# Kernel optimization log

Hardware: AMD Instinct MI355X
Metric: run time of the kernel (lower is better)

The kernel has to match this reference:

```python
import math
import jax, jax.numpy as jnp
from jax import lax
import numpy as np


D_MODEL = 1024
BATCH = 8
SEQ = 4096
DEPTH = 2

GRID_W = 64
CTX_LEN = 256
N_MIXERS = 4
GROUP_WIDTH = D_MODEL // N_MIXERS
MIX_WIDTH = N_MIXERS * GROUP_WIDTH
Q_BLOCK = 128
CHUNK = 128
ROPE_THETA = 10000.0
NORM_EPS = 1e-6
FFN_RES = 0.5
D_FF = ((8 * D_MODEL // 3 + 127) // 128) * 128
N_MOD = 9

A_HEADS = 4
A_V_DIM = GROUP_WIDTH // A_HEADS
A_QK_DIM = A_V_DIM // 2
B_HEADS = 4
B_KV_HEADS = 2
B_HEAD_DIM = GROUP_WIDTH // B_HEADS
C_GROUPS = 4
C_GROUP_DIM = GROUP_WIDTH // C_GROUPS
D_HEADS = 4
D_V_DIM = GROUP_WIDTH // D_HEADS
D_NOPE_DIM = D_V_DIM
D_ROPE_DIM = D_V_DIM // 2
D_Q_RANK = D_MODEL // 4
D_KV_RANK = D_MODEL // 8

IN_SIZES = (A_HEADS * 2 * A_QK_DIM, A_HEADS * 2 * A_QK_DIM, A_HEADS * A_V_DIM,
            B_HEADS * B_HEAD_DIM, B_KV_HEADS * B_HEAD_DIM, B_KV_HEADS * B_HEAD_DIM,
            GROUP_WIDTH, GROUP_WIDTH,
            D_Q_RANK, D_KV_RANK, D_ROPE_DIM)
IN_WIDTH = (2 * A_HEADS * 2 * A_QK_DIM + A_HEADS * A_V_DIM + B_HEADS * B_HEAD_DIM
            + 2 * B_KV_HEADS * B_HEAD_DIM + 2 * GROUP_WIDTH + D_Q_RANK + D_KV_RANK + D_ROPE_DIM)


def rms_norm(x, g):
    xf = x.astype(jnp.float32)
    y = xf * lax.rsqrt(jnp.mean(xf * xf, axis=-1, keepdims=True) + NORM_EPS)
    return (y * g.astype(jnp.float32)).astype(x.dtype)


def layer_norm(x, g, b):
    xf = x.astype(jnp.float32)
    mu = jnp.mean(xf, axis=-1, keepdims=True)
    xc = xf - mu
    y = xc * lax.rsqrt(jnp.mean(xc * xc, axis=-1, keepdims=True) + NORM_EPS)
    return (y * g.astype(jnp.float32) + b.astype(jnp.float32)).astype(x.dtype)


def split_cols(p, sizes):
    idx = [int(i) for i in np.cumsum(sizes)[:-1]]
    return jnp.split(p, idx, axis=-1)


def swiglu(h, w1, w2):
    g, u = jnp.split(h @ w1, 2, axis=-1)
    return (jax.nn.silu(g) * u) @ w2


def lambda_init(layer_idx):
    return 0.8 - 0.6 * math.exp(-0.3 * layer_idx)


def axial_rope_tables(n_rows, rot_dim):
    rows = jnp.repeat(jnp.arange(n_rows, dtype=jnp.float32), GRID_W)
    cols = jnp.tile(jnp.arange(GRID_W, dtype=jnp.float32), n_rows)
    axis_dim = rot_dim // 2
    inv_freq = ROPE_THETA ** (-jnp.arange(0, axis_dim, 2, dtype=jnp.float32) / axis_dim)
    ang_r = rows[:, None] * inv_freq[None, :]
    ang_c = cols[:, None] * inv_freq[None, :]
    return (jnp.cos(ang_r), jnp.sin(ang_r), jnp.cos(ang_c), jnp.sin(ang_c))


def apply_rope_axis(x, cos, sin):
    half = x.shape[-1] // 2
    shp = (1, x.shape[1]) + (1,) * (x.ndim - 3) + (half,)
    cos = cos.reshape(shp)
    sin = sin.reshape(shp)
    xf = x.astype(jnp.float32)
    x1, x2 = xf[..., :half], xf[..., half:]
    return jnp.concatenate([x1 * cos - x2 * sin, x2 * cos + x1 * sin], axis=-1).astype(x.dtype)


def apply_rope_2d(x, tabs):
    cr, sr, cc, sc = tabs
    a = x.shape[-1] // 2
    return jnp.concatenate([apply_rope_axis(x[..., :a], cr, sr),
                            apply_rope_axis(x[..., a:], cc, sc)], axis=-1)


def sweep_query_blocks(fn, q):
    b, s = q.shape[:2]
    nb = s // Q_BLOCK
    qb = jnp.moveaxis(q.reshape((b, nb, Q_BLOCK) + q.shape[2:]), 1, 0)
    out = jnp.moveaxis(lax.map(fn, qb), 0, 1)
    return out.reshape((b, s) + out.shape[3:])


def diff_core(q, k, v, lam, scale):
    s = jnp.einsum('bqhmd,bkhmd->bhmqk', q, k).astype(jnp.float32) * scale
    p = jax.nn.softmax(s, axis=-1)
    w = p[:, :, 0] - lam * p[:, :, 1]
    return jnp.einsum('bhqk,bkhd->bqhd', w.astype(v.dtype), v)


def gqa_core(q, k, v, scale):
    s = jnp.einsum('bqhgd,bkhd->bhgqk', q, k).astype(jnp.float32) * scale
    p = jax.nn.softmax(s, axis=-1).astype(v.dtype)
    return jnp.einsum('bhgqk,bkhd->bqhgd', p, v)


def diff_attention_group(pc, pl, lam_vecs, g_subln, lam_init, rope, need_ctx):
    def heads(q, k, v):
        b, s = q.shape[:2]
        return (q.reshape(b, s, A_HEADS, 2, A_QK_DIM), k.reshape(b, s, A_HEADS, 2, A_QK_DIM),
                v.reshape(b, s, A_HEADS, A_V_DIM))
    qc, kc, vc = heads(*pc)
    ql, kl, vl = heads(*pl)
    ql = apply_rope_2d(ql, rope)
    kl = apply_rope_2d(kl, rope)
    lv = lam_vecs.astype(jnp.float32)
    lam = jnp.exp(jnp.sum(lv[0] * lv[1])) - jnp.exp(jnp.sum(lv[2] * lv[3])) + lam_init
    scale = A_QK_DIM ** -0.5
    k_all = jnp.concatenate([kc, kl], axis=1)
    v_all = jnp.concatenate([vc, vl], axis=1)
    o_lat = sweep_query_blocks(lambda qb: diff_core(qb, k_all, v_all, lam, scale), ql)

    def finish(o):
        b, s = o.shape[:2]
        return (rms_norm(o, g_subln) * (1.0 - lam_init)).reshape(b, s, A_HEADS * A_V_DIM)
    o_ctx = finish(diff_core(qc, kc, vc, lam, scale)) if need_ctx else None
    return o_ctx, finish(o_lat)


def gqa_group(pc, pl, g_qn, g_kn, rope, need_ctx):
    def heads(q, k, v):
        b, s = q.shape[:2]
        q = rms_norm(q.reshape(b, s, B_HEADS, B_HEAD_DIM), g_qn)
        k = rms_norm(k.reshape(b, s, B_KV_HEADS, B_HEAD_DIM), g_kn)
        return q, k, v.reshape(b, s, B_KV_HEADS, B_HEAD_DIM)
    qc, kc, vc = heads(*pc)
    ql, kl, vl = heads(*pl)
    ql = apply_rope_2d(ql, rope)
    kl = apply_rope_2d(kl, rope)
    n_rep = B_HEADS // B_KV_HEADS

    def group(q):
        return q.reshape(q.shape[:2] + (B_KV_HEADS, n_rep, B_HEAD_DIM))

    def flat(o):
        return o.reshape(o.shape[:2] + (B_HEADS * B_HEAD_DIM,))
    scale = B_HEAD_DIM ** -0.5
    k_all = jnp.concatenate([kc, kl], axis=1)
    v_all = jnp.concatenate([vc, vl], axis=1)
    o_lat = sweep_query_blocks(lambda qb: gqa_core(qb, k_all, v_all, scale), group(ql))
    o_ctx = flat(gqa_core(group(qc), kc, vc, scale)) if need_ctx else None
    return o_ctx, flat(o_lat)


def chunk_gmlp(u, v, w_sp, b_sp, ln_g, ln_b):
    u = jax.nn.gelu(u)
    v = layer_norm(jax.nn.gelu(v), ln_g, ln_b)
    b, s, _ = v.shape
    vr = v.reshape(b, s // CHUNK, CHUNK, C_GROUPS, C_GROUP_DIM)
    mixed = jnp.einsum('gpq,bnqgc->bnpgc', w_sp, vr) + b_sp.T[None, None, :, :, None]
    return u * mixed.reshape(b, s, C_GROUPS * C_GROUP_DIM)


def mla_group(pc, pl, g_qa, w_uq, g_kva, w_ukv, rope, need_ctx):
    def expand(cq, ckv, kr):
        b, s = cq.shape[:2]
        q = (rms_norm(cq, g_qa) @ w_uq).reshape(b, s, D_HEADS, D_NOPE_DIM + D_ROPE_DIM)
        kv = (rms_norm(ckv, g_kva) @ w_ukv).reshape(b, s, D_HEADS, D_NOPE_DIM + D_V_DIM)
        return (q[..., :D_NOPE_DIM], q[..., D_NOPE_DIM:], kv[..., :D_NOPE_DIM],
                kv[..., D_NOPE_DIM:], kr[:, :, None, :])

    def assemble(qn, qr, kn, kr):
        q = jnp.concatenate([qn, qr], axis=-1)[:, :, :, None, :]
        k = jnp.concatenate([kn, jnp.broadcast_to(kr, kn.shape[:3] + (D_ROPE_DIM,))], axis=-1)
        return q, k
    qn_c, qr_c, kn_c, v_c, kr_c = expand(*pc)
    qn_l, qr_l, kn_l, v_l, kr_l = expand(*pl)
    qr_l = apply_rope_2d(qr_l, rope)
    kr_l = apply_rope_2d(kr_l, rope)
    q_c, k_c = assemble(qn_c, qr_c, kn_c, kr_c)
    q_l, k_l = assemble(qn_l, qr_l, kn_l, kr_l)
    scale = (D_NOPE_DIM + D_ROPE_DIM) ** -0.5

    def flat(o):
        return o.reshape(o.shape[:2] + (D_HEADS * D_V_DIM,))
    k_all = jnp.concatenate([k_c, k_l], axis=1)
    v_all = jnp.concatenate([v_c, v_l], axis=1)
    o_lat = sweep_query_blocks(lambda qb: gqa_core(qb, k_all, v_all, scale), q_l)
    o_ctx = flat(gqa_core(q_c, k_c, v_c, scale)) if need_ctx else None
    return o_ctx, flat(o_lat)


def trunk_layer(x_ctx, x_lat, mod_ctx, mod_lat, params, ropes, lam_init, need_ctx):
    (g_pre, g_post, w_ffn1_in, w_ffn1_out, w_ffn2_in, w_ffn2_out, w_in, w_out,
     lam_vecs, g_subln, g_qnorm, g_knorm, w_spatial, b_spatial, ln_g, ln_b,
     g_q_a, w_uq, g_kv_a, w_ukv) = params
    rope_a, rope_b, rope_d = ropes

    def mod(m, i):
        return m[:, i, None, :]

    def pre(xs, m, j):
        return rms_norm(xs, g_pre[j]) * (1.0 + mod(m, 3 * j + 1)) + mod(m, 3 * j)

    def post(xs, y, m, j, w):
        return xs + w * mod(m, 3 * j + 2) * rms_norm(y, g_post[j])

    x_ctx = post(x_ctx, swiglu(pre(x_ctx, mod_ctx, 0), w_ffn1_in, w_ffn1_out), mod_ctx, 0, FFN_RES)
    x_lat = post(x_lat, swiglu(pre(x_lat, mod_lat, 0), w_ffn1_in, w_ffn1_out), mod_lat, 0, FFN_RES)

    pc = split_cols(pre(x_ctx, mod_ctx, 1) @ w_in, IN_SIZES)
    pl = split_cols(pre(x_lat, mod_lat, 1) @ w_in, IN_SIZES)
    a_c, a_l = diff_attention_group(pc[0:3], pl[0:3], lam_vecs, g_subln, lam_init, rope_a, need_ctx)
    b_c, b_l = gqa_group(pc[3:6], pl[3:6], g_qnorm, g_knorm, rope_b, need_ctx)
    c_l = chunk_gmlp(pl[6], pl[7], w_spatial, b_spatial, ln_g, ln_b)
    d_c, d_l = mla_group(pc[8:11], pl[8:11], g_q_a, w_uq, g_kv_a, w_ukv, rope_d, need_ctx)
    y_lat = jnp.concatenate([a_l, b_l, c_l, d_l], axis=-1) @ w_out
    x_lat = post(x_lat, y_lat, mod_lat, 1, 1.0)

    x_lat = post(x_lat, swiglu(pre(x_lat, mod_lat, 2), w_ffn2_in, w_ffn2_out), mod_lat, 2, FFN_RES)

    if need_ctx:
        c_c = chunk_gmlp(pc[6], pc[7], w_spatial, b_spatial, ln_g, ln_b)
        y_ctx = jnp.concatenate([a_c, b_c, c_c, d_c], axis=-1) @ w_out
        x_ctx = post(x_ctx, y_ctx, mod_ctx, 1, 1.0)
        x_ctx = post(x_ctx, swiglu(pre(x_ctx, mod_ctx, 2), w_ffn2_in, w_ffn2_out), mod_ctx, 2, FFN_RES)
    return x_ctx, x_lat


def setup_inputs(seed: int = 0) -> dict:
    key = jax.random.key(seed)
    ks = jax.random.split(key, 26)
    f32 = jnp.float32
    L = DEPTH

    def nrm(k, shape, s):
        return jax.random.normal(k, shape, f32) * s

    def gain(k, shape):
        return 1.0 + 0.05 * jax.random.normal(k, shape, f32)
    return {
# ... rest of the reference not shown
```

## Files before the change

### kernel.hip

```cpp
#include <hip/hip_runtime.h>
#include <hip/hip_cooperative_groups.h>
#include <stdint.h>
#include <cstdio>
namespace cg = cooperative_groups;

#ifndef MULTI_LAUNCH
#define MULTI_LAUNCH 0
#endif

typedef unsigned short bf16_t;
using bf16x8 = __attribute__((ext_vector_type(8))) short;
using f32x16 = __attribute__((ext_vector_type(16))) float;
using u32x4 = __attribute__((ext_vector_type(4))) unsigned;
using u32x2 = __attribute__((ext_vector_type(2))) unsigned;

#define DI __device__ __forceinline__
#define MFMA32(a, b, c) __builtin_amdgcn_mfma_f32_32x32x16_bf16((a), (b), (c), 0, 0, 0)

constexpr int NT = 4352;
constexpr int NB = 8;
constexpr int MROWS = NB * NT;
constexpr int DM = 1024;
constexpr int DFF = 2816;
constexpr int NIN = 2304;
// ... 517 lines not shown
    __builtin_amdgcn_s_setprio(0);                                                                     \
  } while (0)
#define G8_WAIT_V(n) asm volatile("s_waitcnt vmcnt(" #n ")" ::: "memory")
#define G8_WAIT_L(n) asm volatile("s_waitcnt lgkmcnt(" #n ")" ::: "memory")
#define G8_BAR __builtin_amdgcn_s_barrier()
#define G8_SCHED __builtin_amdgcn_sched_barrier(0)

DI void gemm8_mainloop(const bf16_t* __restrict__ A, int lda, const bf16_t* __restrict__ Bt, int ldb, int K,
                       __attribute__((address_space(3))) char* smem, f32x4 (&acc)[2][2][4][2]) {
  const int tid = otid();
  const int wid = tid >> 6, lane = tid & 63, wr = wid >> 2, wc = wid & 3, fr = lane & 15, fq = lane >> 4;
  int r0, c0, r1, c1;
  stage_rc8(tid * 16, r0, c0);
  stage_rc8(tid * 16 + 8192, r1, c1);
  const int ga0 = r0 * lda + c0, ga1 = r1 * lda + c1, gb0 = r0 * ldb + c0, gb1 = r1 * ldb + c1;
#pragma unroll
  for (int a = 0; a < 2; ++a)
#pragma unroll
    for (int b = 0; b < 2; ++b)
#pragma unroll
      for (int m = 0; m < 4; ++m)
#pragma unroll
        for (int n = 0; n < 2; ++n) acc[a][b][m][n] = (f32x4){0.f, 0.f, 0.f, 0.f};
  bf16x8 At[4][2], B0[2][2], B1[2][2];
  const int nt = K >> 6;
  G8_WAIT_V(0);
  G8_STAGE(G8_SB(0, 0), Bt, gb0, gb1, ldb, 0, 0);
  G8_STAGE(G8_SA(0, 0), A, ga0, ga1, lda, 0, 0);
  G8_STAGE(G8_SB(0, 1), Bt, gb0, gb1, ldb, 128, 0);
  G8_STAGE(G8_SA(0, 1), A, ga0, ga1, lda, 128, 0);
  if (wr == 1) G8_BAR;
  G8_WAIT_V(4); G8_BAR;
  G8_STAGE(G8_SB(1, 0), Bt, gb0, gb1, ldb, 0, 1);
  G8_STAGE(G8_SA(1, 0), A, ga0, ga1, lda, 0, 1);
  G8_STAGE(G8_SB(1, 1), Bt, gb0, gb1, ldb, 128, 1);
  G8_WAIT_V(6); G8_BAR;
#pragma unroll 1
  for (int t = 0; t < nt - 2; t += 2) {
    G8_LDB(B0, 0, 0); G8_SCHED; G8_LDA(At, 0, 0); G8_STAGE(G8_SA(1, 1), A, ga0, ga1, lda, 128, t + 1);
    G8_WAIT_L(8); G8_BAR; G8_WAIT_L(0); G8_MMA(0, 0, At, B0); G8_BAR; G8_SCHED;
    G8_LDB(B1, 0, 1); G8_STAGE(G8_SB(0, 0), Bt, gb0, gb1, ldb, 0, t + 2);
    G8_BAR; G8_WAIT_L(0); G8_MMA(0, 1, At, B1); G8_BAR;
    G8_LDA(At, 0, 1); G8_STAGE(G8_SA(0, 0), A, ga0, ga1, lda, 0, t + 2);
    G8_BAR; G8_WAIT_L(0); G8_MMA(1, 0, At, B0); G8_BAR; G8_SCHED;
    G8_STAGE(G8_SB(0, 1), Bt, gb0, gb1, ldb, 128, t + 2);
    G8_WAIT_V(6); G8_BAR; G8_MMA(1, 1, At, B1); G8_BAR;
    G8_LDB(B0, 1, 0); G8_SCHED; G8_LDA(At, 1, 0); G8_STAGE(G8_SA(0, 1), A, ga0, ga1, lda, 128, t + 2);
    G8_WAIT_L(8); G8_BAR; G8_WAIT_L(0); G8_MMA(0, 0, At, B0); G8_BAR; G8_SCHED;
    G8_LDB(B1, 1, 1); G8_STAGE(G8_SB(1, 0), Bt, gb0, gb1, ldb, 0, t + 3);
    G8_BAR; G8_WAIT_L(0); G8_MMA(0, 1, At, B1); G8_BAR;
    G8_LDA(At, 1, 1); G8_STAGE(G8_SA(1, 0), A, ga0, ga1, lda, 0, t + 3);
    G8_BAR; G8_WAIT_L(0); G8_MMA(1, 0, At, B0); G8_BAR; G8_SCHED;
    G8_STAGE(G8_SB(1, 1), Bt, gb0, gb1, ldb, 128, t + 3);
    G8_WAIT_V(6); G8_BAR; G8_MMA(1, 1, At, B1); G8_BAR;
  }
  {
    G8_LDB(B0, 0, 0); G8_LDA(At, 0, 0); G8_STAGE(G8_SA(1, 1), A, ga0, ga1, lda, 128, nt - 1);
    G8_BAR; G8_WAIT_L(0); G8_MMA(0, 0, At, B0); G8_BAR;
    G8_LDB(B1, 0, 1); G8_BAR; G8_WAIT_L(0); G8_MMA(0, 1, At, B1); G8_BAR;
    G8_LDA(At, 0, 1); G8_WAIT_V(4); G8_BAR; G8_WAIT_L(0); G8_MMA(1, 0, At, B0); G8_MMA(1, 1, At, B1); G8_BAR;
  }
  {
    G8_LDB(B0, 1, 0); G8_LDA(At, 1, 0); G8_WAIT_V(2); G8_BAR; G8_WAIT_L(0); G8_MMA(0, 0, At, B0); G8_BAR;
    G8_LDB(B1, 1, 1); G8_WAIT_V(0); G8_BAR; G8_WAIT_L(0); G8_MMA(0, 1, At, B1); G8_BAR;
    G8_LDA(At, 1, 1); G8_BAR; G8_WAIT_L(0); G8_MMA(1, 0, At, B0); G8_MMA(1, 1, At, B1); G8_BAR;
  }
  if (wr == 0) G8_BAR;
}

DI void gemm8_tile(const Params& p, char* smem_g, int mode, const bf16_t* A, int lda, const bf16_t* Bt, int K, int rt,
                   int ct) {
  f32x4 acc[2][2][4][2];
  const int row0 = rt * 256, col0 = ct * 256;
  gemm8_mainloop(A + (size_t)row0 * lda, lda, Bt + (size_t)col0 * K, K, K,
                 (__attribute__((address_space(3))) char*)smem_g, acc);
  const int tid = otid();
  const int wid = tid >> 6, lane = tid & 63, wr = wid >> 2, wc = wid & 3, fr = lane & 15, fq = lane >> 4;
  const int b = row0 / NT;
  const int rw = row0 + wr * 64 + fq * 4;
  if (mode == EPI_SWIGLU) {
    bf16_t* act = p.r1;
#pragma unroll
    for (int ai = 0; ai < 2; ++ai)
#pragma unroll
      for (int m = 0; m < 4; ++m)
#pragma unroll
        for (int n = 0; n < 2; ++n)
#pragma unroll
          for (int j = 0; j < 4; ++j) {
            float g = acc[ai][0][m][n][j], u = acc[ai][1][m][n][j];
            act[(size_t)(rw + ai * 128 + m * 16 + j) * DFF + ct * 128 + wc * 32 + n * 16 + fr] = f2bf(silu(g) * u);
          }
  } else if (mode == EPI_Y) {
    bf16_t* y = p.r2;
#pragma unroll
    for (int ai = 0; ai < 2; ++ai)
#pragma unroll
      for (int bj = 0; bj < 2; ++bj)
#pragma unroll
        for (int m = 0; m < 4; ++m)
#pragma unroll
          for (int n = 0; n < 2; ++n)
#pragma unroll
            for (int j = 0; j < 4; ++j)
              y[(size_t)(rw + ai * 128 + m * 16 + j) * DM + col0 + bj * 128 + wc * 32 + n * 16 + fr] =
                  f2bf(acc[ai][bj][m][n][j]);
  } else {
    const int tw16 = row0 - b * NT + wr * 64 + (((fq & 1) << 1) | (fq >> 1)) * 4;
#pragma unroll
    for (int bj = 0; bj < 2; ++bj) {
      const int cb = col0 + bj * 128 + wc * 32;
      const bool isAv = (cb >= 512 && cb < 768);
      const bool isBv = (cb >= 1152 && cb < 1280);
      if (isAv || isBv) {
        bf16_t* vt;
        if (isAv) vt = p.r2 + VAT_OFF + (size_t)((b * 4 + (cb - 512) / 64) * 64 + (cb & 32)) * NT;
        else vt = p.r2 + VBT_OFF + (size_t)((b * 2 + (cb - 1152) / 64) * 64 + (cb & 32)) * NT;
#pragma unroll
        for (int ai = 0; ai < 2; ++ai)
#pragma unroll
          for (int m = 0; m < 4; ++m)
#pragma unroll
            for (int n = 0; n < 2; ++n) {
              u32x2 o;
              o[0] = pack2(acc[ai][bj][m][n][0], acc[ai][bj][m][n][1]);
              o[1] = pack2(acc[ai][bj][m][n][2], acc[ai][bj][m][n][3]);
              *(u32x2*)(vt + (size_t)(n * 16 + fr) * NT + tw16 + ai * 128 + m * 16) = o;
            }
      } else {
        bf16_t* pp = p.r1;
#pragma unroll
        for (int ai = 0; ai < 2; ++ai)
#pragma unroll
          for (int m = 0; m < 4; ++m)
#pragma unroll
            for (int n = 0; n < 2; ++n)
#pragma unroll
              for (int j = 0; j < 4; ++j)
                pp[(size_t)(rw + ai * 128 + m * 16 + j) * NIN + cb + n * 16 + fr] = f2bf(acc[ai][bj][m][n][j]);
      }
    }
  }
}

DI int xcd_vb(int bid, int nblk) {
  if (nblk & 7) return bid;
  return (bid & 7) * (nblk >> 3) + (bid >> 3);
}

DI void phase_gemm(const Params& p, char* smem, int bid, int nblk, int mode, int layer, const bf16_t* A, int lda,
                           const bf16_t* Bt, int K, int nct, bool lat_only) {
  const int nrt = lat_only ? 128 : 136;
  const int total = nrt * nct;
  for (int t = xcd_vb(bid, nblk); t < total; t += nblk) {
    int rti = t / nct, ct = t - rti * nct;
    int rt = lat_only ? lat_tile(rti) : rti;
    gemm8_tile(p, smem, mode, A, lda, Bt, K, rt, ct);
  }
}

DI void phase_rowprep(const Params& p, int bid, int nblk, int l) {
  const int tid = otid(); const int lane = tid & 63, w = tid >> 6;
  const int gw = bid * 8 + w, nw = nblk * 8;
  const float* __restrict__ ropeAc = p.rope;
  const float* __restrict__ ropeAs = p.rope + 512;
  const float* __restrict__ ropeBc = p.rope + 1024;
  const float* __restrict__ ropeBs = p.rope + 2048;
  const float gqn = p.g_qnorm[l * 64 + lane], gkn = p.g_knorm[l * 64 + lane];
  float lng[4], lnb[4], gqa[4], gkva[2];
#pragma unroll
  for (int i = 0; i < 4; ++i) {
    lng[i] = p.ln_g[l * 256 + i * 64 + lane];
    lnb[i] = p.ln_b[l * 256 + i * 64 + lane];
    gqa[i] = p.g_q_a[l * 256 + i * 64 + lane];
  }
  gkva[0] = p.g_kv_a[l * 128 + lane];
  gkva[1] = p.g_kv_a[l * 128 + 64 + lane];
  const float scaleA = 0.17677669529663687f * LOG2E;
  const float scaleB = 0.125f * LOG2E;
  bf16_t* __restrict__ qkv = p.r2;
  const int rpw = (MROWS + nw - 1) / nw;
  const int r_begin = gw * rpw, r_end = (r_begin + rpw < MROWS) ? r_begin + rpw : MROWS;
  float na[8], nb_[6], nc[8], nd[6], nkr = 0.f;
#define RPREP_LOAD(Rr)                                                                   \
  do {                                                                                   \
    const bf16_t* _P = p.r1 + (size_t)(Rr) * NIN;                                        \
    _Pragma("unroll") for (int i = 0; i < 8; ++i) na[i] = bf2f(_P[i * 64 + lane]);       \
    _Pragma("unroll") for (int i = 0; i < 6; ++i) nb_[i] = bf2f(_P[768 + i * 64 + lane]); \
    _Pragma("unroll") for (int i = 0; i < 8; ++i) nc[i] = bf2f(_P[1280 + i * 64 + lane]); \
    _Pragma("unroll") for (int i = 0; i < 6; ++i) nd[i] = bf2f(_P[1792 + i * 64 + lane]); \
    nkr = bf2f(_P[2176 + (lane & 31)]);                                                  \
  } while (0)
  if (r_begin < r_end) RPREP_LOAD(r_begin);
  for (int R = r_begin; R < r_end; ++R) {
    const int b = R / NT, t = R - b * NT;
    const bool isctx = t < 256;
    const int pos = t - 256;
    const int prow = pos >> 6, pcol = pos & 63;
    bf16_t* P = p.r1 + (size_t)R * NIN;
    float va[8], vb[6], vc[8], vd[6], vkr;
#pragma unroll
    for (int i = 0; i < 8; ++i) { va[i] = na[i]; vc[i] = nc[i]; }
#pragma unroll
    for (int i = 0; i < 6; ++i) { vb[i] = nb_[i]; vd[i] = nd[i]; }
    vkr = nkr;
    if (R + 1 < r_end) RPREP_LOAD(R + 1);
    {
      const int d = lane & 31;
      const int pa = (d & 16) ? pcol : prow;
      float cs = 1.f, sn = 0.f;
      if (!isctx) { cs = ropeAc[pa * 8 + (d & 7)]; sn = ropeAs[pa * 8 + (d & 7)]; }
      const float sg = (d & 8) ? sn : -sn;
#pragma unroll
      for (int i = 0; i < 4; ++i) {
        const int hm = (i * 64 + lane) >> 5;
        float vq = va[i], vk = va[4 + i];
        float pq = __shfl_xor(vq, 8), pk = __shfl_xor(vk, 8);
        vq = vq * cs + sg * pq;
        vk = vk * cs + sg * pk;
        size_t o = ((size_t)(b * 8 + hm) * NT + t) * 32 + d;
        qkv[QA_OFF + o] = f2bf(vq * scaleA);
        qkv[KA_OFF + o] = f2bf(vk);
      }
    }
    {
      const int d = lane;
      const int pa = (d & 32) ? pcol : prow;
      float cs = 1.f, sn = 0.f;
      if (!isctx) { cs = ropeBc[pa * 16 + (d & 15)]; sn = ropeBs[pa * 16 + (d & 15)]; }
      const float sg = (d & 16) ? sn : -sn;
      float ss[6];
#pragma unroll
      for (int i = 0; i < 6; ++i) ss[i] = vb[i] * vb[i];
#pragma unroll
      for (int o = 32; o >= 1; o >>= 1)
#pragma unroll
        for (int i = 0; i < 6; ++i) ss[i] += __shfl_xor(ss[i], o);
#pragma unroll
      for (int i = 0; i < 6; ++i) {
        float v = vb[i] * rsqrtf(ss[i] * (1.f / 64.f) + EPS) * (i < 4 ? gqn : gkn);
        float pr = __shfl_xor(v, 16);
        v = v * cs + sg * pr;
        if (i < 4) qkv[QB_OFF + ((size_t)(b * 4 + i) * NT + t) * 64 + d] = f2bf(v * scaleB);
        else qkv[KB_OFF + ((size_t)(b * 2 + (i - 4)) * NT + t) * 64 + d] = f2bf(v);
      }
    }
    {
      float s1 = 0.f, sq = 0.f, skv = 0.f;
#pragma unroll
      for (int i = 0; i < 4; ++i) {
        vc[i] = gelu_tanh(vc[i]);
        vc[4 + i] = gelu_tanh(vc[4 + i]);
        s1 += vc[4 + i];
        sq += vd[i] * vd[i];
      }
      skv = vd[4] * vd[4] + vd[5] * vd[5];
#pragma unroll
      for (int o = 32; o >= 1; o >>= 1) {
        s1 += __shfl_xor(s1, o);
        sq += __shfl_xor(sq, o);
        skv += __shfl_xor(skv, o);
      }
      const float mu = s1 * (1.f / 256.f);
      float s2 = 0.f;
#pragma unroll
      for (int i = 0; i < 4; ++i) { vc[4 + i] -= mu; s2 += vc[4 + i] * vc[4 + i]; }
      s2 = wave_sum(s2);
      const float rln = rsqrtf(s2 * (1.f / 256.f) + EPS);
      const float rq = rsqrtf(sq * (1.f / 256.f) + EPS);
      const float rkv = rsqrtf(skv * (1.f / 128.f) + EPS);
#pragma unroll
      for (int i = 0; i < 4; ++i) {
        P[1280 + i * 64 + lane] = f2bf(vc[i]);
        P[1536 + i * 64 + lane] = f2bf(vc[4 + i] * rln * lng[i] + lnb[i]);
        P[1792 + i * 64 + lane] = f2bf(vd[i] * rq * gqa[i]);
      }
      P[2048 + lane] = f2bf(vd[4] * rkv * gkva[0]);
      P[2048 + 64 + lane] = f2bf(vd[5] * rkv * gkva[1]);
    }
    {
      const int d = lane & 31;
      float kr = vkr;
      float pr = __shfl_xor(kr, 8);
      if (!isctx) {
        const int pa = (d & 16) ? pcol : prow;
        kr = kr * ropeAc[pa * 8 + (d & 7)] + ((d & 8) ? pr : -pr) * ropeAs[pa * 8 + (d & 7)];
      }
      if (lane < 32) {
        const bf16_t kb = f2bf(kr);
#pragma unroll
        for (int hd = 0; hd < 4; ++hd) qkv[KD_OFF + ((size_t)(b * 4 + hd) * NT + t) * 96 + 64 + d] = kb;
      }
    }
  }
}

#undef RPREP_LOAD
DI void gmlp_item(const Params& p, char* smem, int l, int ch, int g) {
  const int tid = otid(), lane = tid & 63, w = tid >> 6, r = lane & 31, hh = lane >> 5;
  const int R0 = ch * 128;
  bf16_t* vT = (bf16_t*)smem;
#pragma unroll
  for (int u = 0; u < 2; ++u) {
    const int cid = tid + u * NTHREADS;
    const int q = cid >> 3, cc = cid & 7;
    u32x4 v = *(const u32x4*)(p.r1 + (size_t)(R0 + q) * NIN + 1536 + g * 64 + cc * 8);
#pragma unroll
    for (int j = 0; j < 4; ++j) {
// ... 221 lines not shown
      basea = mrun[0];
      ATT_QK(Sa, sn, 0, basea);
      ATT_PV(Pa, sc, 0);
      ATT_SOFTMAX(Sb, baseb, Pb, NMAP - 1, (j == 0));
      ATT_ADV();
    }
    ATT_PV(Pb, sp, NMAP - 1);
  } else {
#pragma unroll 1
    for (int j = 0; j < nt; j += 2) {
      ATT_WAITG();
      __builtin_amdgcn_s_barrier();
      asm volatile("" ::: "memory");
      ATT_ISSUE(j + 3, si);
      baseb = mrun[0];
      ATT_QK(Sb, sn, 0, baseb);
      ATT_PV(Pb, sp, 0);
      ATT_SOFTMAX(Sa, basea, Pa, 0, (j == 0));
      ATT_ADV();
      ATT_WAITG();
      __builtin_amdgcn_s_barrier();
      asm volatile("" ::: "memory");
      ATT_ISSUE(j + 4, si);
      basea = mrun[0];
      ATT_QK(Sa, sn, 0, basea);
      ATT_PV(Pa, sp, 0);
      ATT_SOFTMAX(Sb, baseb, Pb, 0, false);
      ATT_ADV();
    }
    ATT_PV(Pb, sp, 0);
  }
#undef ATT_ISSUE
#undef ATT_WAITG
#undef ATT_QK
#undef ATT_PV
#undef ATT_SOFTMAX
#undef ATT_ADV
  asm volatile("s_waitcnt vmcnt(0)" ::: "memory");
#pragma unroll
  for (int m = 0; m < NMAP; ++m) lrun[m] += __shfl_xor(lrun[m], 32);
  bf16_t* orow = outp + (size_t)(w * 32 + r) * DM;
  if (NMAP == 1) {
    const float inv = 1.f / lrun[0];
#pragma unroll
    for (int d = 0; d < 2; ++d)
#pragma unroll
      for (int e4 = 0; e4 < 4; ++e4) {
        u32x2 o;
        o[0] = pack2(O[0][d][e4 * 4 + 0] * inv, O[0][d][e4 * 4 + 1] * inv);
        o[1] = pack2(O[0][d][e4 * 4 + 2] * inv, O[0][d][e4 * 4 + 3] * inv);
        *(u32x2*)(orow + d * 32 + 8 * e4 + 4 * hh) = o;
      }
  } else {
    const float i1 = 1.f / lrun[0], i2 = lam / lrun[NMAP - 1];
    float ss = 0.f;
#pragma unroll
    for (int d = 0; d < 2; ++d)
#pragma unroll
      for (int e = 0; e < 16; ++e) {
        float o = O[0][d][e] * i1 - O[NMAP - 1][d][e] * i2;
        O[0][d][e] = o;
        ss += o * o;
      }
    ss += __shfl_xor(ss, 32);
    const float rstd = rsqrtf(ss * (1.f / 64.f) + EPS) * post_scale;
#pragma unroll
    for (int d = 0; d < 2; ++d)
#pragma unroll
      for (int e4 = 0; e4 < 4; ++e4) {
        const int dv = d * 32 + 8 * e4 + 4 * hh;
        u32x2 o;
        o[0] = pack2(O[0][d][e4 * 4 + 0] * rstd * g_subln[dv + 0], O[0][d][e4 * 4 + 1] * rstd * g_subln[dv + 1]);
        o[1] = pack2(O[0][d][e4 * 4 + 2] * rstd * g_subln[dv + 2], O[0][d][e4 * 4 + 3] * rstd * g_subln[dv + 3]);
        *(u32x2*)(orow + dv) = o;
      }
  }
}


template <int DQK>
DI void attn_item_w64(const bf16_t* __restrict__ Qb, const bf16_t* __restrict__ Kb, const bf16_t* __restrict__ Vt,
                      int q0, int nkeys, bf16_t* __restrict__ outp, char* smem_g) {
  typedef __attribute__((address_space(3))) char lchar;
  lchar* smem = (lchar*)smem_g;
  constexpr int CPR = DQK / 8;
  constexpr int KBYTES = 64 * CPR * 16;
  constexpr int STAGE = KBYTES + 8192;
  constexpr int NS = 4;
  constexpr int NKS = KBYTES / 16;
  constexpr int GK = (NKS + NTHREADS - 1) / NTHREADS;
  constexpr int KK = DQK / 16;
  constexpr float THR = 6.0f;
  const int tid = otid();
  const int lane = tid & 63, w = tid >> 6, r = lane & 31, hh = lane >> 5;

  asm volatile("s_waitcnt vmcnt(0)" ::: "memory");
  __builtin_amdgcn_s_barrier();
  asm volatile("" ::: "memory");

  bf16x8 qf[2][KK];
#pragma unroll
  for (int g = 0; g < 2; ++g) {
    const int qrow = q0 + w * 64 + g * 32 + r;
#pragma unroll
    for (int kk = 0; kk < KK; ++kk) qf[g][kk] = *(const bf16x8*)(Qb + (size_t)qrow * DQK + kk * 16 + hh * 8);
  }
  const bf16_t* ksrc[GK];
  int kslot[GK];
#pragma unroll
  for (int u = 0; u < GK; ++u) {
    int sl = tid + u * NTHREADS;
    if (sl >= NKS) sl = tid;
    const int row = sl / CPR, cp = sl % CPR;
    const int c = kswz<CPR>(cp, row);
    ksrc[u] = Kb + (size_t)row * DQK + c * 8;
    kslot[u] = sl * 16;
  }
  const int vrow = tid >> 3, vcp = tid & 7;
  const bf16_t* vsrc = Vt + (size_t)vrow * NT + ((vcp ^ ((vrow >> 1) & 7)) * 8);
  const int vslot = KBYTES + tid * 16;
  const int nt = nkeys >> 6;
#define ATT_ISSUE(tile)                                                                                           \
  do {                                                                                                            \
    const int _tl = (tile) < nt ? (tile) : nt - 1;                                                                \
    lchar* _st = smem + ((tile) & (NS - 1)) * STAGE;                                                              \
    _Pragma("unroll") for (int u = 0; u < GK; ++u) __builtin_amdgcn_global_load_lds(                              \
        (const unsigned*)(ksrc[u] + (size_t)_tl * 64 * DQK), (lds_u32*)(_st + kslot[u]), 16, 0, 0);                \
    __builtin_amdgcn_global_load_lds((const unsigned*)(vsrc + _tl * 64), (lds_u32*)(_st + vslot), 16, 0, 0);      \
  } while (0)
  f32x16 O[2][2];
  float mrun[2], lrun[2];
#pragma unroll
  for (int g = 0; g < 2; ++g) {
    mrun[g] = 0.f;
    lrun[g] = 0.f;
#pragma unroll
    for (int d = 0; d < 2; ++d)
#pragma unroll
      for (int e = 0; e < 16; ++e) O[g][d][e] = 0.f;
  }
  ATT_ISSUE(0);
  ATT_ISSUE(1);
  ATT_ISSUE(2);
  const int kq = (r >> 2) & 3, k8 = (r >> 1) & 7;
#pragma unroll 1
  for (int it = 0; it < nt; ++it) {
    if (GK == 1) asm volatile("s_waitcnt vmcnt(4)" ::: "memory");
    else asm volatile("s_waitcnt vmcnt(6)" ::: "memory");
    __builtin_amdgcn_s_barrier();
    asm volatile("" ::: "memory");
    ATT_ISSUE(it + 3);
    const lchar* cur = smem + (it & (NS - 1)) * STAGE;
    f32x16 S[2][2];
#pragma unroll
    for (int g = 0; g < 2; ++g)
#pragma unroll
      for (int t2 = 0; t2 < 2; ++t2)
#pragma unroll
        for (int e = 0; e < 16; ++e) S[g][t2][e] = -mrun[g];
#pragma unroll
    for (int kk = 0; kk < KK; ++kk)
#pragma unroll
      for (int t2 = 0; t2 < 2; ++t2) {
        const int c = kk * 2 + hh;
        const int cp = (CPR == 8) ? (c ^ k8) : ((c & 12) | ((c & 3) ^ kq));
        bf16x8 a = *(const bf16x8*)(cur + (t2 * 32 + r) * (CPR * 16) + cp * 16);
#pragma unroll
        for (int g = 0; g < 2; ++g) S[g][t2] = MFMA32(a, qf[g][kk], S[g][t2]);
      }
    bf16x8 pb[2][2][2];
#pragma unroll
    for (int g = 0; g < 2; ++g) {
      float mx = fmaxf(S[g][0][0], S[g][1][0]);
#pragma unroll
      for (int e = 1; e < 16; ++e) mx = max3f(mx, S[g][0][e], S[g][1][e]);
      mx = fmaxf(mx, __shfl_xor(mx, 32));
      const bool need = (it == 0) || (mx > THR);
      if (__builtin_amdgcn_ballot_w64(need) != 0ull) {
        const float sh = need ? mx : 0.f;
        const float alpha = (it == 0) ? 1.f : __builtin_amdgcn_exp2f(-sh);
        mrun[g] += sh;
        lrun[g] *= alpha;
#pragma unroll
        for (int d = 0; d < 2; ++d)
#pragma unroll
          for (int e = 0; e < 16; ++e) O[g][d][e] *= alpha;
#pragma unroll
        for (int t2 = 0; t2 < 2; ++t2)
#pragma unroll
          for (int e = 0; e < 16; ++e) S[g][t2][e] -= sh;
      }
      float sum = 0.f;
#pragma unroll
      for (int t2 = 0; t2 < 2; ++t2)
#pragma unroll
        for (int e = 0; e < 16; ++e) {
          float pv = __builtin_amdgcn_exp2f(S[g][t2][e]);
          S[g][t2][e] = pv;
          sum += pv;
        }
      lrun[g] += sum;
#pragma unroll
      for (int t2 = 0; t2 < 2; ++t2)
#pragma unroll
        for (int s2 = 0; s2 < 2; ++s2) {
          u32x4 pk;
#pragma unroll
          for (int j = 0; j < 4; ++j) pk[j] = pack2(S[g][t2][8 * s2 + 2 * j], S[g][t2][8 * s2 + 2 * j + 1]);
          pb[g][t2][s2] = __builtin_bit_cast(bf16x8, pk);
        }
    }
    const lchar* vs = cur + KBYTES;
#pragma unroll
    for (int d = 0; d < 2; ++d)
#pragma unroll
      for (int t2 = 0; t2 < 2; ++t2)
#pragma unroll
        for (int s2 = 0; s2 < 2; ++s2) {
          const int c = t2 * 4 + s2 * 2 + hh;
          bf16x8 vf = *(const bf16x8*)(vs + (d * 32 + r) * 128 + ((c ^ k8) * 16));
#pragma unroll
          for (int g = 0; g < 2; ++g) O[g][d] = MFMA32(vf, pb[g][t2][s2], O[g][d]);
        }
  }
#undef ATT_ISSUE
  asm volatile("s_waitcnt vmcnt(0)" ::: "memory");
#pragma unroll
  for (int g = 0; g < 2; ++g) {
    const float l = lrun[g] + __shfl_xor(lrun[g], 32);
    const float inv = 1.f / l;
    bf16_t* orow = outp + (size_t)(w * 64 + g * 32 + r) * DM;
#pragma unroll
    for (int d = 0; d < 2; ++d)
#pragma unroll
      for (int e4 = 0; e4 < 4; ++e4) {
        u32x2 o;
        o[0] = pack2(O[g][d][e4 * 4 + 0] * inv, O[g][d][e4 * 4 + 1] * inv);
        o[1] = pack2(O[g][d][e4 * 4 + 2] * inv, O[g][d][e4 * 4 + 3] * inv);
        *(u32x2*)(orow + d * 32 + 8 * e4 + 4 * hh) = o;
      }
  }
}

DI void phase_attn(const Params& p, char* smem, int bid, int nblk, int l) {
  const bool lat_only = (l == 1);
  const int nq = lat_only ? 16 : 17;
  const int per = NB * 4 * nq;
  const int total = 3 * per;
  const float lam_init = (l == 0) ? 0.2f : 0.35550906759096927f;
  float lam;
  {
    const float* lv = p.lam_vecs + l * 128;
    float s1 = 0.f, s2 = 0.f;
    for (int i = 0; i < 32; ++i) { s1 += lv[i] * lv[32 + i]; s2 += lv[64 + i] * lv[96 + i]; }
    lam = __builtin_amdgcn_exp2f(s1 * LOG2E) - __builtin_amdgcn_exp2f(s2 * LOG2E) + lam_init;
  }
  const int nA = NB * 4 * 16, nW = NB * 4 * 8;
  const int nlat = nA + 2 * nW;
  const int total_items = nlat + (lat_only ? 0 : 3 * NB * 4);
  for (int t = xcd_vb(bid, nblk); t < total_items; t += nblk) {
    int mixer, bh, q0, nkeys = NT;
    bool wide = false;
    if (t < nA) { mixer = 0; bh = t >> 4; q0 = ((t & 15) + 1) * 256; }
    else if (t < nlat) { const int u = t - nA; mixer = 1 + u / nW; const int v = u % nW; bh = v >> 3; q0 = 256 + (v & 7) * 512; wide = true; }
    else { const int u = t - nlat; mixer = u / (NB * 4); bh = u % (NB * 4); q0 = 0; nkeys = 256; }
    const int b = bh >> 2, hd = bh & 3;
    bf16_t* mixrow = p.h + ((size_t)b * NT + q0) * DM;
    if (mixer == 0) {
      attn_item<32, 2>(p.r2 + QA_OFF + (size_t)(b * 4 + hd) * 2 * NT * 32, p.r2 + KA_OFF + (size_t)(b * 4 + hd) * 2 * NT * 32,
                       p.r2 + VAT_OFF + (size_t)(b * 4 + hd) * 64 * NT, q0, nkeys, mixrow + hd * 64, smem, lam,
                       1.f - lam_init, p.g_subln + l * 64);
    } else if (mixer == 1) {
      const bf16_t* Q = p.r2 + QD_OFF + (size_t)(b * 4 + hd) * NT * 96;
      const bf16_t* K = p.r2 + KD_OFF + (size_t)(b * 4 + hd) * NT * 96;
      const bf16_t* V = p.r2 + VDT_OFF + (size_t)(b * 4 + hd) * 64 * NT;
      if (wide) attn_item_w64<96>(Q, K, V, q0, nkeys, mixrow + 768 + hd * 64, smem);
      else attn_item<96, 1>(Q, K, V, q0, nkeys, mixrow + 768 + hd * 64, smem, 0.f, 0.f, nullptr);
    } else {
      const bf16_t* Q = p.r2 + QB_OFF + (size_t)(b * 4 + hd) * NT * 64;
      const bf16_t* K = p.r2 + KB_OFF + (size_t)(b * 2 + (hd >> 1)) * NT * 64;
      const bf16_t* V = p.r2 + VBT_OFF + (size_t)(b * 2 + (hd >> 1)) * 64 * NT;
      if (wide) attn_item_w64<64>(Q, K, V, q0, nkeys, mixrow + 256 + hd * 64, smem);
      else attn_item<64, 1>(Q, K, V, q0, nkeys, mixrow + 256 + hd * 64, smem, 0.f, 0.f, nullptr);
    }
  }
}


#define XB_TMO      128
#define XB_XCNT(j)  (256  + 64 * (j))
#define XB_XSUB(j)  (1280 + 64 * (j))
#define XB_XGEN(j)  (2304 + 64 * (j))
#define XB_TOP      3328
#define XB_TOPGEN   3392
#define XCD_BAR_WORDS 3456
#define XB_SPIN_CAP (1u << 18)
#define LAS __attribute__((address_space(3)))
DI unsigned xb_ld(unsigned* p) { return __hip_atomic_load(p, __ATOMIC_RELAXED, __HIP_MEMORY_SCOPE_AGENT); }
DI unsigned xb_add(unsigned* p, unsigned v) { return __hip_atomic_fetch_add(p, v, __ATOMIC_RELAXED, __HIP_MEMORY_SCOPE_AGENT); }
DI unsigned xb_xcc_id() { return (unsigned)__builtin_amdgcn_s_getreg((3 << 11) | 20) & 0xFu; }
#define XB_SPIN(cond, bar) do { unsigned _sp = 0; while (cond) { __builtin_amdgcn_s_sleep(1); \
    if ((++_sp & 255u) == 0u) { if (xb_ld(&(bar)[XB_TMO])) break; if (_sp > XB_SPIN_CAP) { atomicAdd(&(bar)[XB_TMO], 1u); break; } } } } while (0)
struct XcdBarrier { unsigned* bar; unsigned x; volatile LAS unsigned* st; };
DI XcdBarrier xcd_barrier_post(unsigned* bar, volatile LAS unsigned* st) {
  XcdBarrier b; b.bar = bar; b.x = xb_xcc_id(); b.st = st;
  if (threadIdx.x == 0) (void)xb_add(&bar[XB_XCNT(b.x)], 1u);
  return b;
}
DI void xcd_barrier_complete(unsigned* bar, unsigned x, unsigned& nloc, unsigned& nx) {
  const unsigned G = gridDim.x * gridDim.y * gridDim.z;
  unsigned sum, cnt, mine, sp = 0u;
  for (;;) {
    sum = 0u; cnt = 0u; mine = 0u;
#pragma unroll
    for (unsigned j = 0; j < 16; ++j) { const unsigned c = xb_ld(&bar[XB_XCNT(j)]); sum += c; cnt += (c > 0u) ? 1u : 0u; mine = (j == x) ? c : mine; }
    if (sum == G) break;
    __builtin_amdgcn_s_sleep(1);
    if ((++sp & 255u) == 0u) { if (xb_ld(&bar[XB_TMO])) break; if (sp > XB_SPIN_CAP) { atomicAdd(&bar[XB_TMO], 1u); break; } }
  }
  nloc = mine > 0u ? mine : 1u; nx = cnt > 0u ? cnt : 1u;
}
DI void xcd_barrier(const XcdBarrier& b) {
  asm volatile("s_waitcnt vmcnt(0)" ::: "memory");
  __syncthreads();
  if (threadIdx.x == 0) {
    unsigned* bar = b.bar;
    __builtin_amdgcn_s_waitcnt(0);
    unsigned nloc = b.st[0], nx = b.st[1];
    if (nloc == 0u) { xcd_barrier_complete(bar, b.x, nloc, nx); b.st[0] = nloc; b.st[1] = nx; }
    const unsigned old = xb_add(&bar[XB_XSUB(b.x)], 1u);
    const unsigned gen = old / nloc;
    if (old + 1u == (gen + 1u) * nloc) {
      __builtin_amdgcn_fence(__ATOMIC_RELEASE, "agent");
      asm volatile("s_waitcnt vmcnt(0)" ::: "memory");
      const unsigned og = xb_add(&bar[XB_TOP], 1u);
      const unsigned tg = og / nx;
      if (og + 1u == (tg + 1u) * nx) xb_add(&bar[XB_TOPGEN], 1u);
      else XB_SPIN(xb_ld(&bar[XB_TOPGEN]) == tg, bar);
      __builtin_amdgcn_fence(__ATOMIC_ACQUIRE, "agent");
      xb_add(&bar[XB_XGEN(b.x)], 1u);
      asm volatile("s_waitcnt vmcnt(0)" ::: "memory");
    } else {
      XB_SPIN(xb_ld(&bar[XB_XGEN(b.x)]) == gen, bar);
      __builtin_amdgcn_fence(__ATOMIC_ACQUIRE, "agent");
      asm volatile("s_waitcnt vmcnt(0)" ::: "memory");
    }
  }
  __syncthreads();
}

DI const Params& kp() {
  auto k = __builtin_amdgcn_kernarg_segment_ptr();
  asm volatile("" : "+s"(k));
  return *(const Params*)k;
}

#ifndef PROG
#define PROG 0xBA9876543210ull
#define NSTEP 12
#endif
constexpr int N_PHASES = 2 + 2 * NSTEP;
#ifndef PMASK
#define PMASK 0xffff
#endif
#define PM(k) ((PMASK >> (k)) & 1)
#ifndef REPMASK
#define REPMASK 0
#endif

__global__ void __launch_bounds__(NTHREADS) trunk_megakernel(Params p) {
  __shared__ __attribute__((aligned(16))) char smem[131072 + 16];
  cg::grid_group grid = cg::this_grid();
  const int bid = blockIdx.x, nblk = gridDim.x;
  if (threadIdx.x == 0) *(uint4*)(smem + 131072) = make_uint4(0u, 0u, 0u, 0u);
  __syncthreads();
  XcdBarrier xb;
// ... 79 lines not shown
```

Baseline: 5.429 ms.

## Group GEMM tiles by row and batch LDS reads in attention inner loop

The GEMM phase now walks tiles in groups of eight row tiles per column tile, so consecutive blocks reuse the same A rows and B columns in L2. The attention inner loop replaces compiler-generated LDS loads with inline ds_read_b128 batches and explicit lgkmcnt waits, so K and V fragment loads are issued ahead and overlap with the MFMAs. The hand-written waits rely on exact counts and on nothing else being in flight on LDS, and the batched fragments raise register pressure.

Result: no change. 5.343 ms (-1.6%).

```diff
diff --git a/kernel.hip b/kernel.hip
--- a/kernel.hip
+++ b/kernel.hip
@@ -693,8 +693,12 @@
                            const bf16_t* Bt, int K, int nct, bool lat_only) {
   const int nrt = lat_only ? 128 : 136;
   const int total = nrt * nct;
+  const int nig = 8 * nct;
   for (int t = xcd_vb(bid, nblk); t < total; t += nblk) {
-    int rti = t / nct, ct = t - rti * nct;
+    const int gid = t / nig, fm = gid * 8;
+    const int gsz = (nrt - fm) < 8 ? (nrt - fm) : 8;
+    const int rem = t - gid * nig;
+    int rti = fm + rem % gsz, ct = rem / gsz;
     int rt = lat_only ? lat_tile(rti) : rti;
     gemm8_tile(p, smem, mode, A, lda, Bt, K, rt, ct);
   }
@@ -1222,22 +1226,36 @@
     ATT_ISSUE(it + 3);
     const lchar* cur = smem + (it & (NS - 1)) * STAGE;
     f32x16 S[2][2];
-#pragma unroll
-    for (int g = 0; g < 2; ++g)
-#pragma unroll
-      for (int t2 = 0; t2 < 2; ++t2)
-#pragma unroll
-        for (int e = 0; e < 16; ++e) S[g][t2][e] = -mrun[g];
-#pragma unroll
-    for (int kk = 0; kk < KK; ++kk)
-#pragma unroll
-      for (int t2 = 0; t2 < 2; ++t2) {
-        const int c = kk * 2 + hh;
-        const int cp = (CPR == 8) ? (c ^ k8) : ((c & 12) | ((c & 3) ^ kq));
-        bf16x8 a = *(const bf16x8*)(cur + (t2 * 32 + r) * (CPR * 16) + cp * 16);
-#pragma unroll
-        for (int g = 0; g < 2; ++g) S[g][t2] = MFMA32(a, qf[g][kk], S[g][t2]);
-      }
+    {
+      constexpr int KSTEP = (KK > 4) ? 3 : KK;
+      const unsigned kbase = (unsigned)(size_t)cur + r * (CPR * 16);
+#pragma unroll
+      for (int g = 0; g < 2; ++g)
+#pragma unroll
+        for (int t2 = 0; t2 < 2; ++t2)
+#pragma unroll
+          for (int e = 0; e < 16; ++e) S[g][t2][e] = -mrun[g];
+#pragma unroll
+      for (int kb = 0; kb < KK; kb += KSTEP) {
+        bf16x8 kf[2 * KSTEP];
+#pragma unroll
+        for (int k2 = 0; k2 < KSTEP; ++k2) {
+          const int c = (kb + k2) * 2 + hh;
+          const int cp = (CPR == 8) ? (c ^ k8) : ((c & 12) | ((c & 3) ^ kq));
+          const unsigned ad = kbase + cp * 16;
+          asm volatile("ds_read_b128 %0, %1" : "=v"(kf[2 * k2]) : "v"(ad));
+          asm volatile("ds_read_b128 %0, %1 offset:%2" : "=v"(kf[2 * k2 + 1]) : "v"(ad), "n"(32 * CPR * 16));
+        }
+#pragma unroll
+        for (int k2 = 0; k2 < KSTEP; ++k2)
+#pragma unroll
+          for (int t2 = 0; t2 < 2; ++t2) {
+            asm volatile("s_waitcnt lgkmcnt(%1)" : "+v"(kf[2 * k2 + t2]) : "n"(2 * KSTEP - 1 - (2 * k2 + t2)));
+#pragma unroll
+            for (int g = 0; g < 2; ++g) S[g][t2] = MFMA32(kf[2 * k2 + t2], qf[g][kb + k2], S[g][t2]);
+          }
+      }
+    }
     bf16x8 pb[2][2][2];
 #pragma unroll
     for (int g = 0; g < 2; ++g) {
@@ -1280,18 +1298,24 @@
           pb[g][t2][s2] = __builtin_bit_cast(bf16x8, pk);
         }
     }
-    const lchar* vs = cur + KBYTES;
-#pragma unroll
-    for (int d = 0; d < 2; ++d)
-#pragma unroll
-      for (int t2 = 0; t2 < 2; ++t2)
-#pragma unroll
-        for (int s2 = 0; s2 < 2; ++s2) {
-          const int c = t2 * 4 + s2 * 2 + hh;
-          bf16x8 vf = *(const bf16x8*)(vs + (d * 32 + r) * 128 + ((c ^ k8) * 16));
-#pragma unroll
-          for (int g = 0; g < 2; ++g) O[g][d] = MFMA32(vf, pb[g][t2][s2], O[g][d]);
+    {
+      bf16x8 vf[8];
+      const unsigned vbase = (unsigned)(size_t)cur + KBYTES + r * 128;
+#pragma unroll
+      for (int q = 0; q < 4; ++q) {
+        const unsigned ad = vbase + (((q * 2 + hh) ^ k8) * 16);
+        asm volatile("ds_read_b128 %0, %1" : "=v"(vf[2 * q]) : "v"(ad));
+        asm volatile("ds_read_b128 %0, %1 offset:4096" : "=v"(vf[2 * q + 1]) : "v"(ad));
+      }
+#pragma unroll
+      for (int q = 0; q < 4; ++q)
+#pragma unroll
+        for (int d = 0; d < 2; ++d) {
+          asm volatile("s_waitcnt lgkmcnt(%1)" : "+v"(vf[2 * q + d]) : "n"(7 - (2 * q + d)));
+#pragma unroll
+          for (int g = 0; g < 2; ++g) O[g][d] = MFMA32(vf[2 * q + d], pb[g][q >> 1][q & 1], O[g][d]);
         }
+    }
   }
 #undef ATT_ISSUE
   asm volatile("s_waitcnt vmcnt(0)" ::: "memory");
```
